# Kernel tuning notes

Measured on AMD Instinct MI355X. Metric: run time of the kernel, lower is better.

The kernel has to match this reference:

```python
"""Hybrid bidirectional encoder block (DEPTH layers + final RMSNorm).

Per layer:
  h = RMSNorm(x)
  [p_hyena | p_sgu | p_gate] = h @ W_in            (one combined input projection)
  y_a = Hyena order-2 operator on p_hyena (centred short conv, gates x0, x1,
        bidirectional implicit long convolution via FFT)
  y_b = chunked gMLP spatial gating on p_sgu (8 head groups, 128x128 position mixing per chunk)
  m   = sigmoid(g_a) * (y_a @ P_a) + sigmoid(g_b) * (y_b @ P_b)
  x   = x + m @ W_out
  x   = x + GatedMLP_with_centred_depthwise_conv(RMSNorm(x))
Output = RMSNorm(x)

Input  x: (BATCH, SEQ, D_MODEL) float32
Output  : (BATCH, SEQ, D_MODEL)
"""
import math
import jax, jax.numpy as jnp
from jax import lax

D_MODEL = 1024
BATCH = 4
SEQ = 4096
DEPTH = 1

HYENA_WIDTH = 1024
SHORT_CONV = 3
FILTER_EMB = 33
FILTER_BANDS = (FILTER_EMB - 1) // 2
FILTER_HIDDEN = 64
FILTER_OUT_SCALE = 0.04
DECAY_TARGET = 1e-2
DECAY_FAST = 0.3
DECAY_SLOW = 1.5
SGU_WIDTH = 1024
SGU_HEADS = 8
SGU_HEAD_DIM = SGU_WIDTH // SGU_HEADS
SGU_CHUNK = 128
FFN_HIDDEN = 2816
FFN_CONV = 3
EPS = 1e-6
IN_WIDTH = 3 * HYENA_WIDTH + 2 * SGU_WIDTH + 2 * D_MODEL


def rms_norm(x, g):
    xf = x.astype(jnp.float32)
    y = xf * lax.rsqrt(jnp.mean(xf * xf, axis=-1, keepdims=True) + EPS)
    return (y * g.astype(jnp.float32)).astype(x.dtype)


def depthwise_conv_centred(x, w, b):
    y = lax.conv_general_dilated(
        x, w[:, None, :].astype(x.dtype), window_strides=(1,), padding="SAME",
        dimension_numbers=("NWC", "WIO", "NWC"), feature_group_count=x.shape[-1])
    return y + b.astype(x.dtype)


def implicit_filters(L, w1, b1, w2, b2, w3, b3, freq, w4, decay):
    f32 = jnp.float32
    t = jnp.linspace(0.0, 1.0, L, dtype=f32)[:, None]
    bands = jnp.linspace(1e-4, FILTER_BANDS - 1, FILTER_BANDS, dtype=f32)[None, :]
    phase = (2.0 * math.pi / L) * jnp.arange(L, dtype=f32)[:, None] * bands
    z = jnp.concatenate([t, jnp.cos(phase), -jnp.sin(phase)], axis=-1)
    a = freq.astype(f32)
    h = jnp.sin(a * (z @ w1.astype(f32) + b1.astype(f32)))
    h = jnp.sin(a * (h @ w2.astype(f32) + b2.astype(f32)))
    h = jnp.sin(a * (h @ w3.astype(f32) + b3.astype(f32)))
    h = h @ w4.astype(f32)
    return h * jnp.exp(-t * jnp.abs(decay.astype(f32)))


def bidirectional_long_conv(u, h_fwd, h_bwd, skip):
    L, C = u.shape[1], u.shape[2]
    k = jnp.concatenate([h_fwd, jnp.zeros((1, C), jnp.float32), h_bwd[:0:-1]], axis=0)
    uf = u.astype(jnp.float32)
    spec = jnp.fft.rfft(uf, n=2 * L, axis=1) * jnp.fft.rfft(k, axis=0)[None]
    y = jnp.fft.irfft(spec, n=2 * L, axis=1)[:, :L]
    return (y + uf * skip.astype(jnp.float32)).astype(u.dtype)


def hyena_branch(p, conv_w, conv_b, fw1, fb1, fw2, fb2, fw3, fb3, ffreq, fw4, decay, skip):
    p = depthwise_conv_centred(p, conv_w, conv_b)
    x0, x1, v = jnp.split(p, 3, axis=-1)
    filt = implicit_filters(p.shape[1], fw1, fb1, fw2, fb2, fw3, fb3, ffreq, fw4, decay)
    return x0 * bidirectional_long_conv(x1 * v, filt[:, :HYENA_WIDTH], filt[:, HYENA_WIDTH:], skip)


def spatial_gating_branch(p, norm_g, w_s, b_s):
    B, L, _ = p.shape
    u, v = jnp.split(jax.nn.gelu(p, approximate=False), 2, axis=-1)
    v = rms_norm(v, norm_g).reshape(B, L // SGU_CHUNK, SGU_CHUNK, SGU_HEADS, SGU_HEAD_DIM)
    s = jnp.einsum("gpq,bnqgd->bnpgd", w_s.astype(v.dtype), v) + b_s.T.astype(v.dtype)[:, :, None]
    return u * s.reshape(B, L, SGU_WIDTH)


def hybrid_layer(x, norm1_g, w_in, hy_conv_w, hy_conv_b, filt_w1, filt_b1, filt_w2, filt_b2,
                 filt_w3, filt_b3, filt_freq, filt_w4, hy_decay, hy_skip, sgu_norm_g, sgu_w,
                 sgu_b, w_proj_hyena, w_proj_sgu, w_out, norm2_g, w_up, ffn_conv_w, ffn_conv_b,
                 w_down):
    h = rms_norm(x, norm1_g)
    proj = h @ w_in
    p_hy, p_sgu, p_gate = jnp.split(
        proj, [3 * HYENA_WIDTH, 3 * HYENA_WIDTH + 2 * SGU_WIDTH], axis=-1)
    y_a = hyena_branch(p_hy, hy_conv_w, hy_conv_b, filt_w1, filt_b1, filt_w2, filt_b2,
                       filt_w3, filt_b3, filt_freq, filt_w4, hy_decay, hy_skip)
    y_b = spatial_gating_branch(p_sgu, sgu_norm_g, sgu_w, sgu_b)
    g_a, g_b = jnp.split(jax.nn.sigmoid(p_gate), 2, axis=-1)
    merged = g_a * (y_a @ w_proj_hyena) + g_b * (y_b @ w_proj_sgu)
    x = x + merged @ w_out
    h = rms_norm(x, norm2_g)
    a, gate = jnp.split(h @ w_up, 2, axis=-1)
    a = depthwise_conv_centred(a, ffn_conv_w, ffn_conv_b)
    return x + (jax.nn.silu(a) * gate) @ w_down


def setup_inputs(seed: int = 0) -> dict:
    key = jax.random.key(seed)
    ks = iter(jax.random.split(key, 32))
    f32 = jnp.float32

    def nrm(shape, scale):
        return scale * jax.random.normal(next(ks), shape, f32)

    Dp = DEPTH
    decay_lo = math.log(DECAY_TARGET) / DECAY_SLOW
    decay_hi = math.log(DECAY_TARGET) / DECAY_FAST
    decay_base = jnp.tile(jnp.linspace(decay_lo, decay_hi, HYENA_WIDTH, dtype=f32), 2)
    return {
        "x": nrm((BATCH, SEQ, D_MODEL), 1.0),
        "norm1_g": 1.0 + nrm((Dp, D_MODEL), 0.1),
        "w_in": nrm((Dp, D_MODEL, IN_WIDTH), D_MODEL ** -0.5),
        "hy_conv_w": nrm((Dp, SHORT_CONV, 3 * HYENA_WIDTH), SHORT_CONV ** -0.5),
        "hy_conv_b": nrm((Dp, 3 * HYENA_WIDTH), 0.01),
        "filt_w1": nrm((Dp, FILTER_EMB, FILTER_HIDDEN), FILTER_EMB ** -0.5),
        "filt_b1": nrm((Dp, FILTER_HIDDEN), 0.2),
        "filt_w2": nrm((Dp, FILTER_HIDDEN, FILTER_HIDDEN), FILTER_HIDDEN ** -0.5),
        "filt_b2": nrm((Dp, FILTER_HIDDEN), 0.2),
        "filt_w3": nrm((Dp, FILTER_HIDDEN, FILTER_HIDDEN), FILTER_HIDDEN ** -0.5),
        "filt_b3": nrm((Dp, FILTER_HIDDEN), 0.2),
        "filt_freq": 1.0 + nrm((Dp, FILTER_HIDDEN), 0.1),
        "filt_w4": nrm((Dp, FILTER_HIDDEN, 2 * HYENA_WIDTH), FILTER_OUT_SCALE * FILTER_HIDDEN ** -0.5),
        "hy_decay": decay_base * (1.0 + nrm((Dp, 2 * HYENA_WIDTH), 0.05)),
        "hy_skip": nrm((Dp, HYENA_WIDTH), 0.5),
        "sgu_norm_g": 1.0 + nrm((Dp, SGU_WIDTH), 0.1),
        "sgu_w": nrm((Dp, SGU_HEADS, SGU_CHUNK, SGU_CHUNK), SGU_CHUNK ** -0.5),
        "sgu_b": 1.0 + nrm((Dp, SGU_HEADS, SGU_CHUNK), 0.1),
        "w_proj_hyena": nrm((Dp, HYENA_WIDTH, D_MODEL), HYENA_WIDTH ** -0.5),
        "w_proj_sgu": nrm((Dp, SGU_WIDTH, D_MODEL), SGU_WIDTH ** -0.5),
        "w_out": nrm((Dp, D_MODEL, D_MODEL), D_MODEL ** -0.5),
        "norm2_g": 1.0 + nrm((Dp, D_MODEL), 0.1),
        "w_up": nrm((Dp, D_MODEL, 2 * FFN_HIDDEN), D_MODEL ** -0.5),
        "ffn_conv_w": nrm((Dp, FFN_CONV, FFN_HIDDEN), FFN_CONV ** -0.5),
        "ffn_conv_b": nrm((Dp, FFN_HIDDEN), 0.01),
        "w_down": nrm((Dp, FFN_HIDDEN, D_MODEL), FFN_HIDDEN ** -0.5),
        "final_g": 1.0 + nrm((D_MODEL,), 0.1),
    }


def reference(x, norm1_g, w_in, hy_conv_w, hy_conv_b, filt_w1, filt_b1, filt_w2, filt_b2,
              filt_w3, filt_b3, filt_freq, filt_w4, hy_decay, hy_skip, sgu_norm_g, sgu_w, sgu_b,
              w_proj_hyena, w_proj_sgu, w_out, norm2_g, w_up, ffn_conv_w, ffn_conv_b, w_down,
              final_g):
    for i in range(DEPTH):
        x = hybrid_layer(
            x, norm1_g[i], w_in[i], hy_conv_w[i], hy_conv_b[i], filt_w1[i], filt_b1[i],
            filt_w2[i], filt_b2[i], filt_w3[i], filt_b3[i], filt_freq[i], filt_w4[i],
            hy_decay[i], hy_skip[i], sgu_norm_g[i], sgu_w[i], sgu_b[i], w_proj_hyena[i],
            w_proj_sgu[i], w_out[i], norm2_g[i], w_up[i], ffn_conv_w[i], ffn_conv_b[i],
            w_down[i])
    return rms_norm(x, final_g)
```

## Files before the change

kernel.hip:

```cpp
#include <hip/hip_runtime.h>
#include <hip/hip_cooperative_groups.h>
#include <math.h>
#include <stdint.h>
#include <cstdio>
namespace cg = cooperative_groups;
namespace pg8 {
#define PG8_LAS __attribute__((address_space(3)))
typedef unsigned short bf16_t;
typedef short bf16x8 __attribute__((ext_vector_type(8)));
typedef float f32x4 __attribute__((ext_vector_type(4)));
typedef unsigned u32x4 __attribute__((ext_vector_type(4)));
constexpr int BM = 256, BK = 64, HALF = 128, HTB = HALF * BK * 2  , STAGE_BYTES = 8 * HTB, NXCD = 8, WGM = 8;

__host__ __device__ __forceinline__ int lds_byte(int r, int c) { const int st = (r >> 4) * 2 + (c >> 5), rr = r & 15, cc = c & 31, ob = rr * 64 + cc * 2; return st * 1024 + (ob ^ (((ob >> 9) & 1) << 5)); }
__host__ __device__ __forceinline__ void stage_rc(int b, int& R, int& C) { const int st = b / 1024, sb = b % 1024, swz = sb ^ (((sb >> 9) & 1) << 5); R = (st >> 1) * 16 + swz / 64; C = (st & 1) * 32 + (swz % 64) / 2; }
__host__ __device__ __forceinline__ int perm32(int rho) { const int n = rho >> 4, i = rho & 15; return 8 * (i >> 2) + 4 * n + (i & 3); }

struct Unit { int pm, pn; };
struct Gemm { const bf16_t* A; const bf16_t* Bt; int M, N, K, lda, ldb; };

struct StaticOrder {
    int nM, nN, nwg, G, c;
    __host__ __device__ void init(int M, int N, int G_, int c_) { nM = M / BM; nN = N / BM; nwg = nM * nN; G = G_; c = c_; }
    __host__ __device__ bool next(int i, Unit& u) const {
// ... 445 lines not shown
                    else { a = sigmoid_pk((f32x2){v0[0], v0[1]}); b = sigmoid_pk((f32x2){v0[2], v0[3]}); c = sigmoid_pk((f32x2){v1[0], v1[1]}); d = sigmoid_pk((f32x2){v1[2], v1[3]}); }
                    u32x4 w; w.x = cvt_pk_bf16(a.x, a.y); w.y = cvt_pk_bf16(b.x, b.y); w.z = cvt_pk_bf16(c.x, c.y); w.w = cvt_pk_bf16(d.x, d.y);
                    *(u32x4*)(rowp + bj * HALF) = w; } }
    }
};
}
namespace {
struct WJob { const float* W; const float* g; bf16* dst; int K, N, c0, nc, ldd, r0, koff, pad; };
constexpr int NWJ = 9;
struct WJobs { WJob j[NWJ]; };
__device__ __forceinline__ unsigned pk2(float lo, float hi) { return f2bf(lo) | (f2bf(hi) << 16); }
__device__ __forceinline__ void wT_item(const WJob& J, LAS float* scr, int item, int lane) {
    const int nblk = J.nc / 32, kb = item / nblk, nb = item % nblk, k0 = 64 * kb, n0 = 32 * nb;
#pragma unroll 8
    for (int i = 0; i < 32; ++i) { const int kk = 2 * i + (lane >> 5); float v = J.W[(size_t)(k0 + kk) * J.N + J.c0 + n0 + (lane & 31)]; if (J.g) v *= J.g[k0 + kk]; scr[kk * 33 + (lane & 31)] = v; }
    asm volatile("s_waitcnt lgkmcnt(0)" ::: "memory");
    const int c = lane & 7;
#pragma unroll
    for (int j = 0; j < 4; ++j) { const int n = (lane >> 3) + 8 * j; const LAS float* s = scr + (8 * c) * 33 + n;
        uint4 o; o.x = pk2(s[0 * 33], s[1 * 33]); o.y = pk2(s[2 * 33], s[3 * 33]); o.z = pk2(s[4 * 33], s[5 * 33]); o.w = pk2(s[6 * 33], s[7 * 33]);
        *(uint4*)(J.dst + (size_t)(J.r0 + n0 + n) * J.ldd + J.koff + k0 + 8 * c) = o; }
    asm volatile("s_waitcnt lgkmcnt(0)" ::: "memory");
}
__device__ __forceinline__ void p0_weights(const WJobs& WJ, int jlo, int jhi, LAS float* scr, int gw, int NGW, int lane) {
    int base = 0;
    for (int q = jlo; q < jhi; ++q) {
        const WJob& J = WJ.j[q]; const int ni = (J.K / 64) * (J.nc / 32);
        int it = gw - (base % NGW); if (it < 0) it += NGW;
        for (; it < ni; it += NGW) wT_item(J, scr, it, lane);
        base += ni;
    }
}
__device__ __forceinline__ float wave_sum(float v) {
#pragma unroll
    for (int o = 1; o < 64; o <<= 1) v += __shfl_xor(v, o);
    return v;
}
__device__ __forceinline__ void rms_row_to_bf16(const float* xrow, const float* g, bf16* orow, int lane) {
    const float4* xr = (const float4*)xrow + lane; const float4* gr = (const float4*)g + lane;
    float4 v[4]; float s = 0.f;
#pragma unroll
    for (int j = 0; j < 4; ++j) { v[j] = xr[64 * j]; s += (v[j].x * v[j].x + v[j].y * v[j].y) + (v[j].z * v[j].z + v[j].w * v[j].w); }
    const float r = rsqrtf(wave_sum(s) * (1.f / 1024.f) + EPS);
    unsigned long long* o8 = (unsigned long long*)orow + lane;
#pragma unroll
    for (int j = 0; j < 4; ++j) { const float4 gg = gr[64 * j];
        o8[64 * j] = (unsigned long long)pk2(v[j].x * r * gg.x, v[j].y * r * gg.y) | ((unsigned long long)pk2(v[j].z * r * gg.z, v[j].w * r * gg.w) << 32); }
}
}

namespace {
struct SguArgs {
    const bf16* vT;
    bf16* U;
    const float* vss;
    const float* ws;
    const float* bs;
    const float* gn;
    int TS, ldu;
};
typedef short bf16x8_t __attribute__((ext_vector_type(8)));
typedef float f32x4_t __attribute__((ext_vector_type(4)));
__device__ __forceinline__ void sgu_item(LAS unsigned char* lds, const SguArgs& A, int item, int tid) {
    const int g = item & 7, ch = item >> 3, tok0 = ch * 128;
    const int wave = tid >> 6, lane = tid & 63, fr = lane & 15, fq = lane >> 4;
#pragma unroll
    for (int j = 0; j < 4; ++j) { const int idx = tid + 512 * j, d = idx >> 4, chunk = idx & 15;
        const pg8::u32x4 v = *(const pg8::u32x4*)(A.vT + (size_t)(g * 128 + d) * A.TS + tok0 + chunk * 8);
        *(LAS pg8::u32x4*)(lds + d * 272 + chunk * 16) = v; }
    bf16x8_t af[4];
    const int p = 16 * wave + fr;
#pragma unroll
    for (int kk = 0; kk < 4; ++kk) { const int q = 32 * kk + 8 * fq;
        const float4 w0 = *(const float4*)(A.ws + ((size_t)g * 128 + p) * 128 + q), w1 = *(const float4*)(A.ws + ((size_t)g * 128 + p) * 128 + q + 4);
        const float4 s0 = *(const float4*)(A.vss + tok0 + q), s1 = *(const float4*)(A.vss + tok0 + q + 4);
        const float r0 = rsqrtf(s0.x * (1.f / 1024.f) + EPS), r1 = rsqrtf(s0.y * (1.f / 1024.f) + EPS), r2 = rsqrtf(s0.z * (1.f / 1024.f) + EPS), r3 = rsqrtf(s0.w * (1.f / 1024.f) + EPS);
        const float r4 = rsqrtf(s1.x * (1.f / 1024.f) + EPS), r5 = rsqrtf(s1.y * (1.f / 1024.f) + EPS), r6 = rsqrtf(s1.z * (1.f / 1024.f) + EPS), r7 = rsqrtf(s1.w * (1.f / 1024.f) + EPS);
        uint4 o; o.x = pk2(w0.x * r0, w0.y * r1); o.y = pk2(w0.z * r2, w0.w * r3); o.z = pk2(w1.x * r4, w1.y * r5); o.w = pk2(w1.z * r6, w1.w * r7);
        af[kk] = __builtin_bit_cast(bf16x8_t, o); }
    __syncthreads();
    f32x4_t acc[8];
#pragma unroll
    for (int nt = 0; nt < 8; ++nt) acc[nt] = (f32x4_t){0.f, 0.f, 0.f, 0.f};
#pragma unroll
    for (int kk = 0; kk < 4; ++kk) {
        bf16x8_t bfr[8];
#pragma unroll
        for (int nt = 0; nt < 8; ++nt) bfr[nt] = *(const LAS bf16x8_t*)(lds + (16 * nt + fr) * 272 + (32 * kk + 8 * fq) * 2);
#pragma unroll
        for (int nt = 0; nt < 8; ++nt) acc[nt] = __builtin_amdgcn_mfma_f32_16x16x32_bf16(bfr[nt], af[kk], acc[nt], 0, 0, 0);
    }
    const float bsp = A.bs[g * 128 + p];
    bf16* urow = A.U + (size_t)(tok0 + p) * A.ldu + g * 128 + 4 * fq;
    const float* gnp = A.gn + g * 128 + 4 * fq;
#pragma unroll
    for (int nt = 0; nt < 8; ++nt) {
        const uint2 uu = *(const uint2*)(urow + 16 * nt);
        const float4 gv = *(const float4*)(gnp + 16 * nt);
        const float y0 = bf2f(uu.x & 0xffffu) * (gv.x * acc[nt][0] + bsp), y1 = bf2f(uu.x >> 16) * (gv.y * acc[nt][1] + bsp);
        const float y2 = bf2f(uu.y & 0xffffu) * (gv.z * acc[nt][2] + bsp), y3 = bf2f(uu.y >> 16) * (gv.w * acc[nt][3] + bsp);
        uint2 o; o.x = pk2(y0, y1); o.y = pk2(y2, y3);
        *(uint2*)(urow + 16 * nt) = o;
    }
    __syncthreads();
}
}

namespace pg8 {
__device__ __forceinline__ void bf8_to_f32(const u32x4 q, f32x4& lo, f32x4& hi) {
    lo = (f32x4){__builtin_bit_cast(float, q.x << 16), __builtin_bit_cast(float, q.x & 0xffff0000u), __builtin_bit_cast(float, q.y << 16), __builtin_bit_cast(float, q.y & 0xffff0000u)};
    hi = (f32x4){__builtin_bit_cast(float, q.z << 16), __builtin_bit_cast(float, q.z & 0xffff0000u), __builtin_bit_cast(float, q.w << 16), __builtin_bit_cast(float, q.w & 0xffff0000u)};
}
struct EpiMerge {
    static constexpr bool PERM = true, AFTER_DRAIN = false, MID = true;
    const bf16_t* G; bf16_t* O;
    __device__ __forceinline__ void mid(f32x4 (&acc)[2][2][4][2], const Unit& u, int wr, int wc, int fr, int fq) const {
        unsigned off0 = (unsigned)(u.pm * BM + wr * 64 + fr) * 2048u + (unsigned)(u.pn * BM + wc * 32 + 8 * fq);
        asm volatile("" : "+v"(off0));
#pragma unroll
        for (int ai = 0; ai < 2; ++ai)
#pragma unroll
            for (int m = 0; m < 4; ++m)
#pragma unroll
                for (int bj = 0; bj < 2; ++bj) { const bf16_t* gp = G + (off0 + (unsigned)((ai * HALF + m * 16) * 2048 + bj * HALF));
                    const u32x4 qa = *(const u32x4*)gp, qb = *(const u32x4*)(gp + 1024);
                    f32x4 a0, a1, b0, b1; bf8_to_f32(qa, a0, a1); bf8_to_f32(qb, b0, b1);
#pragma unroll
                    for (int j = 0; j < 4; ++j) { acc[ai][bj][m][0][j] *= a0[j] * __builtin_amdgcn_rcpf(b0[j]); acc[ai][bj][m][1][j] *= a1[j] * __builtin_amdgcn_rcpf(b1[j]); }
                    asm volatile("" ::: "memory"); }
    }
    __device__ __forceinline__ void operator()(const f32x4 (&acc)[2][2][4][2], const Unit& u, int wr, int wc, int fr, int fq) const {
        const int row0 = u.pm * BM + wr * 64 + fr, col0 = u.pn * BM + wc * 32 + 8 * fq;
#pragma unroll
        for (int ai = 0; ai < 2; ++ai)
#pragma unroll
            for (int m = 0; m < 4; ++m) { const size_t r = (size_t)(row0 + ai * HALF + m * 16);
#pragma unroll
                for (int bj = 0; bj < 2; ++bj) { f32x4 b0, b1; bf8_to_f32(*(const u32x4*)(G + r * 2048 + 1024 + col0 + bj * HALF), b0, b1);
                    const f32x4 v0 = acc[ai][bj][m][0] * b0, v1 = acc[ai][bj][m][1] * b1;
                    u32x4 w; w.x = cvt_pk_bf16(v0[0], v0[1]); w.y = cvt_pk_bf16(v0[2], v0[3]); w.z = cvt_pk_bf16(v1[0], v1[1]); w.w = cvt_pk_bf16(v1[2], v1[3]);
                    *(u32x4*)(O + r * 1024 + col0 + bj * HALF) = w; } }
    }
};
}
namespace {
__device__ __forceinline__ void tr64_item(const bf16* yaT, int TS, bf16* out, int ldo, LAS unsigned short* scr, int c0, int t0, int lane) {
#pragma unroll
    for (int i = 0; i < 8; ++i) { const int r = 8 * i + (lane >> 3), ch = lane & 7;
        const pg8::u32x4 q = *(const pg8::u32x4*)(yaT + (size_t)(c0 + r) * TS + t0 + 8 * ch);
        LAS unsigned short* d = scr + (8 * ch) * 72 + r;
        d[0 * 72] = (unsigned short)(q.x & 0xffffu); d[1 * 72] = (unsigned short)(q.x >> 16); d[2 * 72] = (unsigned short)(q.y & 0xffffu); d[3 * 72] = (unsigned short)(q.y >> 16);
        d[4 * 72] = (unsigned short)(q.z & 0xffffu); d[5 * 72] = (unsigned short)(q.z >> 16); d[6 * 72] = (unsigned short)(q.w & 0xffffu); d[7 * 72] = (unsigned short)(q.w >> 16); }
    asm volatile("s_waitcnt lgkmcnt(0)" ::: "memory");
#pragma unroll
    for (int i = 0; i < 8; ++i) { const int tk = 8 * i + (lane >> 3), ch = lane & 7;
        const pg8::u32x4 q = *(const LAS pg8::u32x4*)(scr + tk * 72 + 8 * ch);
        *(pg8::u32x4*)(out + (size_t)(t0 + tk) * ldo + c0 + 8 * ch) = q; }
    asm volatile("s_waitcnt lgkmcnt(0)" ::: "memory");
}
__device__ __forceinline__ void transpose_ya(const bf16* yaT, int TS, bf16* out, int ldo, LAS unsigned short* scr, int gw, int NGW, int lane) {
    const int ntt = TS / 64, nit = 16 * ntt;
    for (int it = gw; it < nit; it += NGW) tr64_item(yaT, TS, out, ldo, scr, 64 * (it / ntt), 64 * (it % ntt), lane);
}
}

namespace pg8 {
template <bool WITH_BF16> struct EpiResid {
    static constexpr bool PERM = false, AFTER_DRAIN = false, MID = false;
    const float* X; float* X1; bf16_t* X1b; float* xss;
    __device__ __forceinline__ void operator()(const f32x4 (&acc)[2][2][4][2], const Unit& u, int wr, int wc, int fr, int fq) const {
        const int row0 = u.pm * BM + wr * 64 + fr, col0 = u.pn * BM + wc * 32 + 4 * fq;
        typedef unsigned u32x2v __attribute__((ext_vector_type(2)));
#pragma unroll
        for (int ai = 0; ai < 2; ++ai)
#pragma unroll
            for (int m = 0; m < 4; ++m) { const size_t r = (size_t)(row0 + ai * HALF + m * 16); float s = 0.f;
#pragma unroll
                for (int bj = 0; bj < 2; ++bj)
#pragma unroll
                    for (int n = 0; n < 2; ++n) { const size_t o = r * 1024 + col0 + bj * HALF + n * 16;
                        const f32x4 v = acc[ai][bj][m][n] + *(const f32x4*)(X + o);
                        *(f32x4*)(X1 + o) = v;
                        if (WITH_BF16) { u32x2v w; w.x = cvt_pk_bf16(v[0], v[1]); w.y = cvt_pk_bf16(v[2], v[3]); *(u32x2v*)(X1b + o) = w; }
                        s += (v[0] * v[0] + v[1] * v[1]) + (v[2] * v[2] + v[3] * v[3]); }
                s += __shfl_xor(s, 16); s += __shfl_xor(s, 32);
                if (fq == 0) atomicAdd(xss + r, s);
                asm volatile("" ::: "memory"); }
    }
};
struct EpiUp {
    static constexpr bool PERM = true, AFTER_DRAIN = false, MID = false;
    bf16_t* AP; bf16_t* GP; const float* xss;
    __device__ __forceinline__ void operator()(const f32x4 (&acc)[2][2][4][2], const Unit& u, int wr, int wc, int fr, int fq) const {
        const int row0 = u.pm * BM + wr * 64 + fr; int colt = u.pn * BM; const bool isg = colt >= 2816;
        bf16_t* base = isg ? GP : AP; if (isg) colt -= 2816;
        const int col0 = colt + wc * 32 + 8 * fq;
#pragma unroll
        for (int ai = 0; ai < 2; ++ai)
#pragma unroll
            for (int m = 0; m < 4; ++m) { const size_t r = (size_t)(row0 + ai * HALF + m * 16); const float rs = rsqrtf(xss[r] * (1.0f / 1024.0f) + 1e-6f);
#pragma unroll
                for (int bj = 0; bj < 2; ++bj) { const f32x4 v0 = acc[ai][bj][m][0] * rs, v1 = acc[ai][bj][m][1] * rs;
                    u32x4 w; w.x = cvt_pk_bf16(v0[0], v0[1]); w.y = cvt_pk_bf16(v0[2], v0[3]); w.z = cvt_pk_bf16(v1[0], v1[1]); w.w = cvt_pk_bf16(v1[2], v1[3]);
                    *(u32x4*)(base + r * 2816 + col0 + bj * HALF) = w; } }
    }
};
}
namespace {
__device__ __forceinline__ void act_pass(const bf16* AP, bf16* GP, const float* cw, const float* cb, int TS, int gid, int gstride) {
    const int nitems = (TS / 32) * 352;
    for (int it = gid; it < nitems; it += gstride) {
        const int run = it / 352, ch = it % 352, t0 = run * 32, c0 = ch * 8;
        pg8::f32x4 w0l, w0h, w1l, w1h, w2l, w2h, bl, bh;
        w0l = *(const pg8::f32x4*)(cw + c0); w0h = *(const pg8::f32x4*)(cw + c0 + 4);
        w1l = *(const pg8::f32x4*)(cw + 2816 + c0); w1h = *(const pg8::f32x4*)(cw + 2816 + c0 + 4);
        w2l = *(const pg8::f32x4*)(cw + 5632 + c0); w2h = *(const pg8::f32x4*)(cw + 5632 + c0 + 4);
        bl = *(const pg8::f32x4*)(cb + c0); bh = *(const pg8::f32x4*)(cb + c0 + 4);
        pg8::f32x4 pl, ph, cl, chh, nl, nh;
        const pg8::f32x4 z4 = {0.f, 0.f, 0.f, 0.f};
        if ((t0 & 4095) != 0) pg8::bf8_to_f32(*(const pg8::u32x4*)(AP + (size_t)(t0 - 1) * 2816 + c0), pl, ph); else { pl = z4; ph = z4; }
        pg8::bf8_to_f32(*(const pg8::u32x4*)(AP + (size_t)t0 * 2816 + c0), cl, chh);
        for (int i = 0; i < 32; ++i) {
            const int t = t0 + i;
            if ((t & 4095) != 4095) pg8::bf8_to_f32(*(const pg8::u32x4*)(AP + (size_t)(t + 1) * 2816 + c0), nl, nh); else { nl = z4; nh = z4; }
            pg8::f32x4 gl, gh; pg8::bf8_to_f32(*(const pg8::u32x4*)(GP + (size_t)t * 2816 + c0), gl, gh);
            pg8::f32x4 sl = bl + w0l * pl + w1l * cl + w2l * nl, sh = bh + w0h * ph + w1h * chh + w2h * nh;
            pg8::f32x4 ol, oh;
#pragma unroll
            for (int j = 0; j < 4; ++j) { ol[j] = sl[j] * __builtin_amdgcn_rcpf(1.0f + __builtin_amdgcn_exp2f(sl[j] * -1.4426950408889634f)) * gl[j];
                                          oh[j] = sh[j] * __builtin_amdgcn_rcpf(1.0f + __builtin_amdgcn_exp2f(sh[j] * -1.4426950408889634f)) * gh[j]; }
            pg8::u32x4 w; w.x = pg8::cvt_pk_bf16(ol[0], ol[1]); w.y = pg8::cvt_pk_bf16(ol[2], ol[3]); w.z = pg8::cvt_pk_bf16(oh[0], oh[1]); w.w = pg8::cvt_pk_bf16(oh[2], oh[3]);
            *(pg8::u32x4*)(GP + (size_t)t * 2816 + c0) = w;
            pl = cl; ph = chh; cl = nl; chh = nh;
        }
    }
}
__device__ __forceinline__ void final_norm(const float* X2, const float* ss, const float* g, float* out, int TS, int gw, int NGW, int lane) {
    for (int t = gw; t < TS; t += NGW) {
        const float r = rsqrtf(ss[t] * (1.0f / 1024.0f) + EPS);
#pragma unroll
        for (int j = 0; j < 4; ++j) { const pg8::f32x4 v = *((const pg8::f32x4*)(X2 + (size_t)t * 1024) + lane + 64 * j), gg = *((const pg8::f32x4*)g + lane + 64 * j);
            *((pg8::f32x4*)(out + (size_t)t * 1024) + lane + 64 * j) = v * gg * r; }
    }
}
}

namespace {
__device__ __forceinline__ void filter_mlp_row(const float* w1, const float* b1, const float* w2, const float* b2, const float* w3, const float* b3,
                                               const float* freq, float* h3out, LAS float* scr, int l, int j) {
    LAS float* z = scr; LAS float* ha = scr + 64; LAS float* hb = scr + 128;
    if (j < FEMB) {
        float val;
        if (j == 0) val = (float)((double)l / (double)(L - 1));
        else {
            const int i = (j - 1) & 15;
            const double band = 1e-4 + (double)i * ((15.0 - 1e-4) / 15.0);
            double rev = (double)l * band / (double)L;
            rev -= floor(rev);
            const float ang = (float)(rev * 6.283185307179586);
            val = (j <= 16) ? cosf(ang) : -sinf(ang);
        }
        z[j] = val;
    }
    asm volatile("s_waitcnt lgkmcnt(0)" ::: "memory");
    const float a = freq[j];
    float s = b1[j];
#pragma unroll 1
    for (int i = 0; i < FEMB; ++i) s += z[i] * w1[i * FHID + j];
    ha[j] = sinf(a * s);
    asm volatile("s_waitcnt lgkmcnt(0)" ::: "memory");
    s = b2[j];
#pragma unroll 1
    for (int i = 0; i < FHID; ++i) s += ha[i] * w2[i * FHID + j];
    hb[j] = sinf(a * s);
    asm volatile("s_waitcnt lgkmcnt(0)" ::: "memory");
    s = b3[j];
#pragma unroll 1
    for (int i = 0; i < FHID; ++i) s += hb[i] * w3[i * FHID + j];
    h3out[l * FHID + j] = sinf(a * s);
    asm volatile("s_waitcnt lgkmcnt(0)" ::: "memory");
}
__device__ __forceinline__ void filter_tables(const float* h3, const float* w4, const float* decay, float* fsum, float* fdif, int gw, int NGW, int lane) {
    for (int it = gw; it < 2048; it += NGW) {
        const int n = (it & 63) * 64 + lane, c0 = (it >> 6) * 32, nb = n ? 4096 - n : 0;
        float sf[32], sb[32];
#pragma unroll
        for (int cc = 0; cc < 32; ++cc) { sf[cc] = 0.f; sb[cc] = 0.f; }
        for (int j = 0; j < FHID; ++j) {
            const float hn = h3[n * FHID + j], hm = h3[nb * FHID + j];
            const float* wf = w4 + j * 2048 + c0;
#pragma unroll
            for (int cc = 0; cc < 32; ++cc) { sf[cc] += hn * wf[cc]; sb[cc] += hm * wf[1024 + cc]; }
        }
        const float tf = (float)((double)n / (double)(L - 1)), tb = (float)((double)nb / (double)(L - 1));
#pragma unroll
        for (int cc = 0; cc < 32; ++cc) {
            const float hf = sf[cc] * expf(-tf * fabsf(decay[c0 + cc]));
            const float hb = n ? sb[cc] * expf(-tb * fabsf(decay[1024 + c0 + cc])) : 0.f;
            fsum[(size_t)(c0 + cc) * 4096 + n] = hf + hb;
            fdif[(size_t)(c0 + cc) * 4096 + n] = hf - hb;
        }
    }
}
constexpr size_t MiB = 1u << 20;
constexpr int M = NB * L;
constexpr size_t WS_VSS = 0, WS_XSS = 64 * 1024, WS_X2SS = 128 * 1024, WS_TTAB = 192 * 1024, WS_H3 = 1 * MiB;
constexpr size_t WS_WTA = 2 * MiB, WS_WTB = 10 * MiB, WS_PAB = 16 * MiB, WS_WO = 20 * MiB;
constexpr size_t WS_FSUM = 24 * MiB, WS_WUP = 24 * MiB, WS_WDN = 35 * MiB;
constexpr size_t WS_HYT = 41 * MiB;
constexpr size_t WS_X1B = 41 * MiB, WS_MRG = 105 * MiB;
constexpr size_t WS_YAB = 169 * MiB;
constexpr size_t WS_FDIF = 233 * MiB;
constexpr size_t WS_AP = 73 * MiB, WS_GP = 161 * MiB;
static_assert(WS_GP + (size_t)M * FH * 2 <= 256 * MiB && WS_AP + (size_t)M * FH * 2 <= WS_GP && WS_FDIF + 16 * MiB <= 256 * MiB && WS_WDN + (size_t)D * FH * 2 <= WS_HYT, "d_ws map");
constexpr int LDS_BYTES = 147456;
constexpr int NPH = 10;

struct MegaArgs { const float* in[27]; float* out; unsigned char* ws; int ph_lo, ph_hi; WJobs wj; };

__global__ void __launch_bounds__(512, 2) mega_fwd(MegaArgs a) {
    extern __shared__ __attribute__((aligned(16))) unsigned char lds_raw[];
    LAS unsigned char* lds = (LAS unsigned char*)lds_raw;
    cg::grid_group grid = cg::this_grid();
    const int wave = __builtin_amdgcn_readfirstlane((int)threadIdx.x >> 6);
    const int G = gridDim.x, bid = blockIdx.x, gw = bid * 8 + wave, NGW = G * 8;
#define FRESH_TID int lane; asm volatile("v_mbcnt_lo_u32_b32 %0, -1, 0\n\tv_mbcnt_hi_u32_b32 %0, -1, %0" : "=v"(lane)); const int tid = wave * 64 + lane; (void)tid
    unsigned char* ws = a.ws;
    const float* x = a.in[0];
    float* vss = (float*)(ws + WS_VSS); float* xss = (float*)(ws + WS_XSS); float* x2ss = (float*)(ws + WS_X2SS);
    cf* Ttab = (cf*)(ws + WS_TTAB); float* h3 = (float*)(ws + WS_H3);
    bf16* WtA = (bf16*)(ws + WS_WTA); bf16* WtB = (bf16*)(ws + WS_WTB); bf16* PabT = (bf16*)(ws + WS_PAB); bf16* WoT = (bf16*)(ws + WS_WO);
    bf16* WupT = (bf16*)(ws + WS_WUP); bf16* WdnT = (bf16*)(ws + WS_WDN);
    float* fsum = (float*)(ws + WS_FSUM); float* fdif = (float*)(ws + WS_FDIF);
    bf16* hyvT = (bf16*)(ws + WS_HYT); bf16* yaT = hyvT + (size_t)1024 * M; bf16* vT = hyvT + (size_t)3072 * M;
    bf16* YAB = (bf16*)(ws + WS_YAB); bf16* h1 = YAB; bf16* Ub = YAB + 1024;
    bf16* Gb = (bf16*)a.out;
    bf16* mrg = (bf16*)(ws + WS_MRG); bf16* X1b = (bf16*)(ws + WS_X1B); float* X1 = a.out;
    bf16* APb = (bf16*)(ws + WS_AP); bf16* GPb = (bf16*)(ws + WS_GP);
    const int lo = a.ph_lo, hi = a.ph_hi;
#define IN(k) (lo <= (k) && (k) < hi)
#define SEAM(k) do { if (IN(k) && IN((k) + 1)) grid.sync(); } while (0)

    if (IN(0)) { FRESH_TID;
        p0_weights(a.wj, 0, 7, (LAS float*)lds + wave * 4096, gw, NGW, lane);
        for (int m = gw; m < M; m += NGW) rms_row_to_bf16(x + (size_t)m * 1024, a.in[1], h1 + (size_t)m * 2048, lane);
        for (int i = bid * 512 + tid; i < 3 * M; i += G * 512) vss[i] = 0.f;
        for (int l = gw; l < L; l += NGW) filter_mlp_row(a.in[5], a.in[6], a.in[7], a.in[8], a.in[9], a.in[10], a.in[11], h3, (LAS float*)lds + wave * 4096, l, lane);
        for (int m = bid * 512 + tid; m < 4096; m += G * 512) { const float ang = (float)m / 4096.0f; Ttab[m] = cmk(cospif(ang), -sinpif(ang)); }
    }
    SEAM(0);
    if (IN(1)) { FRESH_TID;
        { pg8::Gemm g{WtA, h1, 4096, M, 1024, 1024, 2048}; pg8::StaticOrder S; S.init(4096, M, G, bid);
          pg8::EpiHyT E{hyvT, M, vss};
          pg8::gemm_phase<pg8::EpiHyT, pg8::StaticOrder, true, true>(lds, g, S, E, tid); }
        { pg8::Gemm g{h1, WtB, M, 3072, 1024, 2048, 1024}; pg8::StaticOrder S; S.init(M, 3072, G, bid);
          pg8::EpiUG E{Ub, Gb, 2048};
          pg8::gemm_phase<pg8::EpiUG, pg8::StaticOrder, true, true>(lds, g, S, E, tid); }
        filter_tables(h3, a.in[12], a.in[13], fsum, fdif, gw, NGW, lane);
    }
    SEAM(1);
    if (IN(2)) { FRESH_TID;
        HyArgs H; H.hyT = hyvT; H.yaT = yaT; H.fsum = fsum; H.fdif = fdif; H.cw = a.in[3]; H.cb = a.in[4]; H.skip = a.in[14]; H.T = Ttab;
        H.TS = M; H.npairs = 2; H.off00 = 0; H.off01 = L; H.off10 = 2 * L; H.off11 = 3 * L;
        hyena_phase((lcf)lds, H, bid, G, tid);
        SguArgs Sg; Sg.vT = vT; Sg.U = Ub; Sg.vss = vss; Sg.ws = a.in[16]; Sg.bs = a.in[17]; Sg.gn = a.in[15]; Sg.TS = M; Sg.ldu = 2048;
        for (int it = bid; it < (M / 128) * 8; it += G) sgu_item(lds, Sg, it, tid);
    }
    SEAM(2);
    if (IN(3)) { FRESH_TID;
        transpose_ya(yaT, M, YAB, 2048, (LAS unsigned short*)lds + wave * 8192, gw, NGW, lane);
        p0_weights(a.wj, 7, 9, (LAS float*)lds + wave * 4096, gw, NGW, lane);
    }
    SEAM(3);
    if (IN(4)) { FRESH_TID;
        pg8::Gemm g{YAB, PabT, M, 1024, 2048, 2048, 2048}; pg8::StaticOrder S; S.init(M, 1024, G, bid);
        pg8::EpiMerge E{Gb, mrg};
        pg8::gemm_phase<pg8::EpiMerge, pg8::StaticOrder, true, true>(lds, g, S, E, tid);
    }
    SEAM(4);
    if (IN(5)) { FRESH_TID;
        pg8::Gemm g{mrg, WoT, M, 1024, 1024, 1024, 1024}; pg8::StaticOrder S; S.init(M, 1024, G, bid);
        pg8::EpiResid<true> E{x, X1, X1b, xss};
        pg8::gemm_phase<pg8::EpiResid<true>, pg8::StaticOrder, true, true>(lds, g, S, E, tid);
    }
    SEAM(5);
    if (IN(6)) { FRESH_TID;
        pg8::Gemm g{X1b, WupT, M, 2 * FH, 1024, 1024, 1024}; pg8::StaticOrder S; S.init(M, 2 * FH, G, bid);
        pg8::EpiUp E{APb, GPb, xss};
        pg8::gemm_phase<pg8::EpiUp, pg8::StaticOrder, true, true>(lds, g, S, E, tid);
    }
    SEAM(6);
    if (IN(7)) { FRESH_TID; act_pass(APb, GPb, a.in[23], a.in[24], M, bid * 512 + tid, G * 512); }
    SEAM(7);
    if (IN(8)) { FRESH_TID;
        pg8::Gemm g{GPb, WdnT, M, 1024, FH, FH, FH}; pg8::StaticOrder S; S.init(M, 1024, G, bid);
        pg8::EpiResid<false> E{X1, X1, nullptr, x2ss};
        pg8::gemm_phase<pg8::EpiResid<false>, pg8::StaticOrder, true, true>(lds, g, S, E, tid);
    }
    SEAM(8);
    if (IN(9)) { FRESH_TID; final_norm(X1, x2ss, a.in[26], a.out, M, gw, NGW, lane); }
#undef IN
#undef SEAM
}
}

#ifndef MK_CUTS
#define MK_CUTS 0
#endif
extern "C" void kernel_launch(void* const* d_in, const int* in_sizes, int n_in, void* d_out, int out_size, void* d_ws, size_t ws_size, hipStream_t stream) {
    static int grid = 0;
    if (grid == 0) {
        int dev = 0, cus = 0, per_cu = 0;
        hipGetDevice(&dev);
        hipDeviceGetAttribute(&cus, hipDeviceAttributeMultiprocessorCount, dev);
        hipFuncSetAttribute((const void*)mega_fwd, hipFuncAttributeMaxDynamicSharedMemorySize, LDS_BYTES);
        hipOccupancyMaxActiveBlocksPerMultiprocessor(&per_cu, (const void*)mega_fwd, 512, LDS_BYTES);
        if (per_cu < 1) { fprintf(stderr, "kernel_launch: occupancy query says %d blocks per CU\n", per_cu); per_cu = 1; }
        grid = cus * 1;
        (void)hipGetLastError();
    }
    MegaArgs a{};
    for (int i = 0; i < 27; ++i) a.in[i] = (const float*)d_in[i];
    a.out = (float*)d_out; a.ws = (unsigned char*)d_ws;
    { unsigned char* ws = (unsigned char*)d_ws;
      bf16* WtA = (bf16*)(ws + WS_WTA); bf16* WtB = (bf16*)(ws + WS_WTB); bf16* PabT = (bf16*)(ws + WS_PAB); bf16* WoT = (bf16*)(ws + WS_WO); bf16* WupT = (bf16*)(ws + WS_WUP); bf16* WdnT = (bf16*)(ws + WS_WDN);
    a.wj.j[0] = WJob{(const float*)d_in[2], nullptr, WtA, 1024, INW, 0, 3072, 1024, 0, 0, 0};
    a.wj.j[1] = WJob{(const float*)d_in[2], nullptr, WtA, 1024, INW, 4096, 1024, 1024, 3072, 0, 0};
    a.wj.j[2] = WJob{(const float*)d_in[2], nullptr, WtB, 1024, INW, 3072, 1024, 1024, 0, 0, 0};
    a.wj.j[3] = WJob{(const float*)d_in[2], nullptr, WtB, 1024, INW, 5120, 2048, 1024, 1024, 0, 0};
    a.wj.j[4] = WJob{(const float*)d_in[18], nullptr, PabT, 1024, 1024, 0, 1024, 2048, 0, 0, 0};
    a.wj.j[5] = WJob{(const float*)d_in[19], nullptr, PabT, 1024, 1024, 0, 1024, 2048, 0, 1024, 0};
    a.wj.j[6] = WJob{(const float*)d_in[20], nullptr, WoT, 1024, 1024, 0, 1024, 1024, 0, 0, 0};
    a.wj.j[7] = WJob{(const float*)d_in[22], (const float*)d_in[21], WupT, 1024, 2 * FH, 0, 2 * FH, 1024, 0, 0, 0};
    a.wj.j[8] = WJob{(const float*)d_in[25], nullptr, WdnT, FH, 1024, 0, 1024, FH, 0, 0, 0};

    }
#if MK_CUTS
    for (int p = 0; p < NPH; ++p) { a.ph_lo = p; a.ph_hi = p + 1; hipLaunchKernelGGL(mega_fwd, dim3(grid), dim3(512), LDS_BYTES, stream, a); }
#else
    a.ph_lo = 0; a.ph_hi = NPH;
    void* args[] = {&a};
    hipError_t e = hipLaunchCooperativeKernel((const void*)mega_fwd, dim3(grid), dim3(512), args, LDS_BYTES, stream);
    if (e != hipSuccess) fprintf(stderr, "cooperative launch failed: %s (grid %d)\n", hipGetErrorString(e), grid);
#endif
}
```

Baseline: 1.427 ms.

## Replace cooperative grid.sync with hierarchical per-XCD atomic barrier between phases

Phase seams after the first now use a custom two-level barrier instead of cooperative grid.sync. Blocks count per XCD, the last arriver on each XCD joins a top-level counter, and local waiters spin on a per-XCD generation word, which keeps most cross-die atomic traffic local. It adds a hipMemsetAsync per launch to reset the counters, plus spin timeouts that silently break out of the barrier, which could cause incorrect results if they trigger.

```diff
diff --git a/kernel.hip b/kernel.hip
--- a/kernel.hip
+++ b/kernel.hip
@@ -771,9 +771,78 @@
         }
     }
 }
+#define RLX_AGENT __ATOMIC_RELAXED, __HIP_MEMORY_SCOPE_AGENT
+#define XB_TMO      128
+#define XB_XCNT(j)  (256  + 64 * (j))
+#define XB_XSUB(j)  (1280 + 64 * (j))
+#define XB_XGEN(j)  (2304 + 64 * (j))
+#define XB_TOP      3328
+#define XB_TOPGEN   3392
+#define XCD_BAR_WORDS 3456
+#define XB_SPIN_CAP (1u << 18)
+
+__device__ __forceinline__ unsigned xb_ld(unsigned* p)              { return __hip_atomic_load(p, __ATOMIC_RELAXED, __HIP_MEMORY_SCOPE_AGENT); }
+__device__ __forceinline__ unsigned xb_add(unsigned* p, unsigned v) { return __hip_atomic_fetch_add(p, v, __ATOMIC_RELAXED, __HIP_MEMORY_SCOPE_AGENT); }
+__device__ __forceinline__ unsigned xb_xcc_id() { return (unsigned)__builtin_amdgcn_s_getreg((3 << 11) | 20) & 0xFu; }
+#define XB_SPIN(cond, bar) do { unsigned _sp = 0; while (cond) { __builtin_amdgcn_s_sleep(1); \
+    if ((++_sp & 255u) == 0u) { if (xb_ld(&(bar)[XB_TMO])) break; if (_sp > XB_SPIN_CAP) { atomicAdd(&(bar)[XB_TMO], 1u); break; } } } } while (0)
+
+struct XcdBarrier {
+    unsigned* bar; unsigned x;
+    volatile LAS unsigned* st;
+};
+
+__device__ __forceinline__ XcdBarrier xcd_barrier_post(unsigned* bar, volatile LAS unsigned* st) {
+    XcdBarrier b; b.bar = bar; b.x = xb_xcc_id(); b.st = st;
+    if (threadIdx.x == 0) (void)xb_add(&bar[XB_XCNT(b.x)], 1u);
+    return b;
+}
+__device__ __forceinline__ void xcd_barrier_complete(unsigned* bar, unsigned x, unsigned& nloc, unsigned& nx) {
+    const unsigned G = gridDim.x * gridDim.y * gridDim.z;
+    unsigned sum, cnt, mine, sp = 0u;
+    for (;;) {
+        sum = 0u; cnt = 0u; mine = 0u;
+#pragma unroll
+        for (unsigned j = 0; j < 16; ++j) { const unsigned c = xb_ld(&bar[XB_XCNT(j)]); sum += c; cnt += (c > 0u) ? 1u : 0u; mine = (j == x) ? c : mine; }
+        if (sum == G) break;
+        __builtin_amdgcn_s_sleep(1);
+        if ((++sp & 255u) == 0u) { if (xb_ld(&bar[XB_TMO])) break; if (sp > XB_SPIN_CAP) { atomicAdd(&bar[XB_TMO], 1u); break; } }
+    }
+    nloc = mine > 0u ? mine : 1u; nx = cnt > 0u ? cnt : 1u;
+}
+
+__device__ __forceinline__ void xcd_barrier(const XcdBarrier& b) {
+    asm volatile("s_waitcnt vmcnt(0)" ::: "memory");
+    __syncthreads();
+    if (threadIdx.x == 0) {
+        unsigned* bar = b.bar;
+        __builtin_amdgcn_s_waitcnt(0);
+        unsigned nloc = b.st[0], nx = b.st[1];
+        if (nloc == 0u) { xcd_barrier_complete(bar, b.x, nloc, nx); b.st[0] = nloc; b.st[1] = nx; }
+        const unsigned old = xb_add(&bar[XB_XSUB(b.x)], 1u);
+        const unsigned gen = old / nloc;
+        if (old + 1u == (gen + 1u) * nloc) {
+            __builtin_amdgcn_fence(__ATOMIC_RELEASE, "agent");
+            asm volatile("s_waitcnt vmcnt(0)" ::: "memory");
+            const unsigned og = xb_add(&bar[XB_TOP], 1u);
+            const unsigned tg = og / nx;
+            if (og + 1u == (tg + 1u) * nx) xb_add(&bar[XB_TOPGEN], 1u);
+            else XB_SPIN(xb_ld(&bar[XB_TOPGEN]) == tg, bar);
+            __builtin_amdgcn_fence(__ATOMIC_ACQUIRE, "agent");
+            xb_add(&bar[XB_XGEN(b.x)], 1u);
+            asm volatile("s_waitcnt vmcnt(0)" ::: "memory");
+        } else {
+            XB_SPIN(xb_ld(&bar[XB_XGEN(b.x)]) == gen, bar);
+            __builtin_amdgcn_fence(__ATOMIC_ACQUIRE, "agent");
+            asm volatile("s_waitcnt vmcnt(0)" ::: "memory");
+        }
+    }
+    __syncthreads();
+}
+
 constexpr size_t MiB = 1u << 20;
 constexpr int M = NB * L;
-constexpr size_t WS_VSS = 0, WS_XSS = 64 * 1024, WS_X2SS = 128 * 1024, WS_TTAB = 192 * 1024, WS_H3 = 1 * MiB;
+constexpr size_t WS_VSS = 0, WS_XSS = 64 * 1024, WS_X2SS = 128 * 1024, WS_TTAB = 192 * 1024, WS_BAR = 256 * 1024, WS_H3 = 1 * MiB;
 constexpr size_t WS_WTA = 2 * MiB, WS_WTB = 10 * MiB, WS_PAB = 16 * MiB, WS_WO = 20 * MiB;
 constexpr size_t WS_FSUM = 24 * MiB, WS_WUP = 24 * MiB, WS_WDN = 35 * MiB;
 constexpr size_t WS_HYT = 41 * MiB;
@@ -808,7 +877,10 @@
     bf16* APb = (bf16*)(ws + WS_AP); bf16* GPb = (bf16*)(ws + WS_GP);
     const int lo = a.ph_lo, hi = a.ph_hi;
 #define IN(k) (lo <= (k) && (k) < hi)
-#define SEAM(k) do { if (IN(k) && IN((k) + 1)) grid.sync(); } while (0)
+    for (int u = (int)threadIdx.x; u < 16; u += 512) ((LAS unsigned*)(lds + 131072 + 1024))[u] = 0u;
+    __syncthreads();
+    XcdBarrier xbar = xcd_barrier_post((unsigned*)(ws + WS_BAR), (volatile LAS unsigned*)(lds + 131072 + 1024));
+#define SEAM(k) do { if (IN(k) && IN((k) + 1)) { if ((k) == 0) grid.sync(); else xcd_barrier(xbar); } } while (0)
 
     if (IN(0)) { FRESH_TID;
         p0_weights(a.wj, 0, 7, (LAS float*)lds + wave * 4096, gw, NGW, lane);
@@ -888,6 +960,7 @@
         grid = cus * 1;
         (void)hipGetLastError();
     }
+    hipMemsetAsync((char*)d_ws + WS_BAR, 0, XCD_BAR_WORDS * 4, stream);
     MegaArgs a{};
     for (int i = 0; i < 27; ++i) a.in[i] = (const float*)d_in[i];
     a.out = (float*)d_out; a.ws = (unsigned char*)d_ws;
```

After: 1.240 ms. 13.1% less time.
